# Performance work log

Measured on AMD Instinct MI355X. Metric: run time of the kernel, lower is better.

Reference implementation:

```python
"""Hybrid streaming-encoder trunk: 4 interleaved layers over a shared residual stream.

Layer i uses token mixer (i mod 3):
  0: chunked attention over a 9-chunk key band with learned clipped relative-position bias
  1: Griffin RG-LRU recurrent branch (causal depthwise conv + real-gated linear recurrence)
  2: forgetting attention (FoX): softmax attention with cumulative log-forget-gate bias
Each branch is Mamba-style widened: its single combined input projection also emits a
SiLU gate path that multiplies the branch output before the output projection.
Sandwich RMSNorm: x <- x + RMSNorm_post(mixer(RMSNorm_pre(x))).

Input  x: (BATCH, SEQ, D_MODEL) float32
Output  : (BATCH, SEQ, D_MODEL)
"""
import jax, jax.numpy as jnp
from jax import lax

D_MODEL = 2048
BATCH = 16
SEQ = 2048
DEPTH = 4

CHUNK = 64
N_MIXERS = 3
N_A = (DEPTH + 2) // 3
N_B = (DEPTH + 1) // 3
N_C = DEPTH // 3

A_HEADS = 16
A_HEAD_DIM = D_MODEL // A_HEADS
A_WIDTH = A_HEADS * A_HEAD_DIM
LEFT_CHUNKS = 8
BAND = (LEFT_CHUNKS + 1) * CHUNK
REL_CLIP = 256
N_REL = 2 * REL_CLIP + 1

RG_WIDTH = 5 * D_MODEL // 4
RG_BLOCKS = 16
RG_BLOCK = RG_WIDTH // RG_BLOCKS
CONV_WIDTH = 4
RG_C = 8.0

C_HEADS = 16
C_HEAD_DIM = D_MODEL // C_HEADS
C_WIDTH = C_HEADS * C_HEAD_DIM
Q_BLOCK = 128

RMS_EPS = 1e-6
NEG_INF = -1e30


def rmsnorm(x, g):
    xf = x.astype(jnp.float32)
    y = xf * lax.rsqrt(jnp.mean(xf * xf, axis=-1, keepdims=True) + RMS_EPS)
    return (y * g.astype(jnp.float32)).astype(x.dtype)


def chunked_rel_attention(q, k, v, rel_bias):
    """q,k,v: (B,S,H,dh); rel_bias: (H, N_REL). Each chunk attends to its own chunk and
    the LEFT_CHUNKS previous chunks (gathered key band of BAND frames)."""
    B, S, H, dh = q.shape
    n_chunks = S // CHUNK
    pad = LEFT_CHUNKS * CHUNK
    kp = jnp.pad(k, ((0, 0), (pad, 0), (0, 0), (0, 0)))
    vp = jnp.pad(v, ((0, 0), (pad, 0), (0, 0), (0, 0)))
    dist = pad + jnp.arange(CHUNK)[:, None] - jnp.arange(BAND)[None, :]
    idx = jnp.clip(dist, -REL_CLIP, REL_CLIP) + REL_CLIP
    bias = rel_bias.astype(jnp.float32)[:, idx]
    scale = A_HEAD_DIM ** -0.5
    band_offsets = jnp.arange(BAND)

    def one_chunk(c):
        start = c * CHUNK
        qb = lax.dynamic_slice_in_dim(q, start, CHUNK, axis=1)
        kb = lax.dynamic_slice_in_dim(kp, start, BAND, axis=1)
        vb = lax.dynamic_slice_in_dim(vp, start, BAND, axis=1)
        s = jnp.einsum('bqhd,bkhd->bhqk', qb, kb).astype(jnp.float32) * scale + bias
        valid = (start - pad + band_offsets) >= 0
        s = jnp.where(valid[None, None, None, :], s, NEG_INF)
        p = jax.nn.softmax(s, axis=-1).astype(vb.dtype)
        return jnp.einsum('bhqk,bkhd->bqhd', p, vb)

    out = lax.map(one_chunk, jnp.arange(n_chunks))
    return out.transpose(1, 0, 2, 3, 4).reshape(B, S, H * dh)


def mixer_a(h, w_in, rel_bias, w_out):
    B, S, _ = h.shape
    proj = jnp.einsum('bsd,de->bse', h, w_in)
    q, k, v, g = jnp.split(proj, 4, axis=-1)
    shp = (B, S, A_HEADS, A_HEAD_DIM)
    o = chunked_rel_attention(q.reshape(shp), k.reshape(shp), v.reshape(shp), rel_bias)
    return jnp.einsum('bse,ed->bsd', o * jax.nn.silu(g), w_out)


def causal_depthwise_conv(x, w, b):
    """x: (B,S,D); w: (CONV_WIDTH, D) taps; left-padded causal depthwise convolution."""
    S = x.shape[1]
    xp = jnp.pad(x, ((0, 0), (CONV_WIDTH - 1, 0), (0, 0)))
    y = xp[:, 0:S] * w[0]
    for t in range(1, CONV_WIDTH):
        y = y + xp[:, t:t + S] * w[t]
    return y + b


def rg_lru(x, w_a, b_a, w_x, b_x, lam):
    """Real-gated linear recurrent unit. x: (B,S,RG_WIDTH)."""
    B, S, _ = x.shape
    xf = x.astype(jnp.float32)
    xb = xf.reshape(B, S, RG_BLOCKS, RG_BLOCK)
    r = jax.nn.sigmoid(jnp.einsum('bsnd,nde->bsne', xb, w_a.astype(jnp.float32)) + b_a.astype(jnp.float32))
    i = jax.nn.sigmoid(jnp.einsum('bsnd,nde->bsne', xb, w_x.astype(jnp.float32)) + b_x.astype(jnp.float32))
    r = r.reshape(B, S, RG_WIDTH)
    i = i.reshape(B, S, RG_WIDTH)
    log_a = -RG_C * jax.nn.softplus(-lam.astype(jnp.float32)) * r
    a = jnp.exp(log_a)
    u = jnp.sqrt(-jnp.expm1(2.0 * log_a)) * (i * xf)

    def combine(left, right):
        a1, b1 = left
        a2, b2 = right
        return a1 * a2, a2 * b1 + b2

    _, hs = lax.associative_scan(combine, (a, u), axis=1)
    return hs.astype(x.dtype)


def mixer_b(h, w_in, conv_w, conv_b, gate_a_w, gate_a_b, gate_x_w, gate_x_b, lam, w_out):
    proj = jnp.einsum('bsd,de->bse', h, w_in)
    xr, g = jnp.split(proj, 2, axis=-1)
    xr = causal_depthwise_conv(xr, conv_w, conv_b)
    hr = rg_lru(xr, gate_a_w, gate_a_b, gate_x_w, gate_x_b, lam)
    return jnp.einsum('bse,ed->bsd', hr * jax.nn.silu(g), w_out)


def forgetting_attention(q, k, v, log_f):
    """q,k,v: (B,S,H,dh); log_f: (B,S,H) float32 log forget gates.
    logit[t,s] = q_t.k_s/sqrt(dh) + sum_{s<j<=t} log f_j, s <= t."""
    B, S, H, dh = q.shape
    n_blocks = S // Q_BLOCK
    cum = jnp.cumsum(log_f, axis=1).transpose(0, 2, 1)
    kpos = jnp.arange(S)
    scale = C_HEAD_DIM ** -0.5

    def one_block(blk):
        start = blk * Q_BLOCK
        qb = lax.dynamic_slice_in_dim(q, start, Q_BLOCK, axis=1)
        cq = lax.dynamic_slice_in_dim(cum, start, Q_BLOCK, axis=2)
        s = jnp.einsum('bqhd,bkhd->bhqk', qb, k).astype(jnp.float32) * scale
        s = s + (cq[..., :, None] - cum[..., None, :])
        qpos = start + jnp.arange(Q_BLOCK)
        s = jnp.where((kpos[None, :] <= qpos[:, None])[None, None], s, NEG_INF)
        p = jax.nn.softmax(s, axis=-1).astype(v.dtype)
        return jnp.einsum('bhqk,bkhd->bqhd', p, v)

    out = lax.map(one_block, jnp.arange(n_blocks))
    return out.transpose(1, 0, 2, 3, 4).reshape(B, S, H * dh)


def mixer_c(h, w_in, f_bias, w_out):
    B, S, _ = h.shape
    proj = jnp.einsum('bsd,de->bse', h, w_in)
    q, k, v, g, f_logit = jnp.split(proj, [C_WIDTH, 2 * C_WIDTH, 3 * C_WIDTH, 4 * C_WIDTH], axis=-1)
    shp = (B, S, C_HEADS, C_HEAD_DIM)
    log_f = jax.nn.log_sigmoid(f_logit.astype(jnp.float32) + f_bias.astype(jnp.float32))
    o = forgetting_attention(q.reshape(shp), k.reshape(shp), v.reshape(shp), log_f)
    return jnp.einsum('bse,ed->bsd', o * jax.nn.silu(g), w_out)


def _dense(k, shape, fan_in):
    return jax.random.normal(k, shape, jnp.float32) * (fan_in ** -0.5)


def setup_inputs(seed: int = 0) -> dict:
    key = jax.random.key(seed)
    ks = jax.random.split(key, 20)
    x = jax.random.normal(ks[0], (BATCH, SEQ, D_MODEL), jnp.float32)
    norm_pre = 1.0 + 0.02 * jax.random.normal(ks[1], (DEPTH, D_MODEL), jnp.float32)
    norm_post = 1.0 + 0.02 * jax.random.normal(ks[2], (DEPTH, D_MODEL), jnp.float32)
    a_w_in = _dense(ks[3], (N_A, D_MODEL, 4 * A_WIDTH), D_MODEL)
    a_rel_bias = 0.1 * jax.random.normal(ks[4], (N_A, A_HEADS, N_REL), jnp.float32)
    a_w_out = _dense(ks[5], (N_A, A_WIDTH, D_MODEL), A_WIDTH)
    b_w_in = _dense(ks[6], (N_B, D_MODEL, 2 * RG_WIDTH), D_MODEL)
    b_conv_w = _dense(ks[7], (N_B, CONV_WIDTH, RG_WIDTH), CONV_WIDTH)
    b_conv_b = 0.01 * jax.random.normal(ks[8], (N_B, RG_WIDTH), jnp.float32)
    b_gate_a_w = _dense(ks[9], (N_B, RG_BLOCKS, RG_BLOCK, RG_BLOCK), RG_BLOCK)
    b_gate_a_b = 0.01 * jax.random.normal(ks[10], (N_B, RG_BLOCKS, RG_BLOCK), jnp.float32)
    b_gate_x_w = _dense(ks[11], (N_B, RG_BLOCKS, RG_BLOCK, RG_BLOCK), RG_BLOCK)
    b_gate_x_b = 0.01 * jax.random.normal(ks[12], (N_B, RG_BLOCKS, RG_BLOCK), jnp.float32)
    u = jax.random.uniform(ks[13], (N_B, RG_WIDTH), jnp.float32, minval=0.9, maxval=0.999)
    a0 = u ** (1.0 / RG_C)
    b_lambda = jnp.log(a0) - jnp.log1p(-a0)
    b_w_out = _dense(ks[14], (N_B, RG_WIDTH, D_MODEL), RG_WIDTH)
    c_w_in = _dense(ks[15], (N_C, D_MODEL, 4 * C_WIDTH + C_HEADS), D_MODEL)
    c_f_bias = 3.0 + 0.5 * jax.random.normal(ks[16], (N_C, C_HEADS), jnp.float32)
    c_w_out = _dense(ks[17], (N_C, C_WIDTH, D_MODEL), C_WIDTH)
    return {"x": x, "norm_pre": norm_pre, "norm_post": norm_post,
            "a_w_in": a_w_in, "a_rel_bias": a_rel_bias, "a_w_out": a_w_out,
            "b_w_in": b_w_in, "b_conv_w": b_conv_w, "b_conv_b": b_conv_b,
            "b_gate_a_w": b_gate_a_w, "b_gate_a_b": b_gate_a_b,
            "b_gate_x_w": b_gate_x_w, "b_gate_x_b": b_gate_x_b,
            "b_lambda": b_lambda, "b_w_out": b_w_out,
            "c_w_in": c_w_in, "c_f_bias": c_f_bias, "c_w_out": c_w_out}


def reference(x, norm_pre, norm_post, a_w_in, a_rel_bias, a_w_out, b_w_in, b_conv_w, b_conv_b,
              b_gate_a_w, b_gate_a_b, b_gate_x_w, b_gate_x_b, b_lambda, b_w_out,
              c_w_in, c_f_bias, c_w_out):
    for i in range(DEPTH):
        m = i % N_MIXERS
        j = i // N_MIXERS
        h = rmsnorm(x, norm_pre[i])
        if m == 0:
            y = mixer_a(h, a_w_in[j], a_rel_bias[j], a_w_out[j])
        elif m == 1:
            y = mixer_b(h, b_w_in[j], b_conv_w[j], b_conv_b[j], b_gate_a_w[j], b_gate_a_b[j],
                        b_gate_x_w[j], b_gate_x_b[j], b_lambda[j], b_w_out[j])
        else:
            y = mixer_c(h, c_w_in[j], c_f_bias[j], c_w_out[j])
        x = x + rmsnorm(y, norm_post[i])
    return x
```

## Files before the change

### kernel.hip

```cpp
#include <hip/hip_runtime.h>
#include <hip/hip_cooperative_groups.h>
#include <cstdio>
#include <cstdint>
namespace cg = cooperative_groups;
namespace pg8 {
#define PG8_LAS __attribute__((address_space(3)))
typedef unsigned short bf16_t;
typedef short bf16x8 __attribute__((ext_vector_type(8)));
typedef float f32x4 __attribute__((ext_vector_type(4)));
typedef unsigned u32x4 __attribute__((ext_vector_type(4)));
constexpr int BM = 256, BK = 64, HALF = 128, HTB = HALF * BK * 2  , STAGE_BYTES = 8 * HTB, NXCD = 8, WGM = 8;

__host__ __device__ __forceinline__ int lds_byte(int r, int c) { const int st = (r >> 4) * 2 + (c >> 5), rr = r & 15, cc = c & 31, ob = rr * 64 + cc * 2; return st * 1024 + (ob ^ (((ob >> 9) & 1) << 5)); }
__host__ __device__ __forceinline__ void stage_rc(int b, int& R, int& C) { const int st = b / 1024, sb = b % 1024, swz = sb ^ (((sb >> 9) & 1) << 5); R = (st >> 1) * 16 + swz / 64; C = (st & 1) * 32 + (swz % 64) / 2; }
__host__ __device__ __forceinline__ int perm32(int rho) { const int n = rho >> 4, i = rho & 15; return 8 * (i >> 2) + 4 * n + (i & 3); }

struct Unit { int pm, pn; };
struct Gemm { const bf16_t* A; const bf16_t* Bt; int M, N, K; };

struct StaticOrder {
    int nM, nN, nwg, G, c;
    __host__ __device__ void init(int M, int N, int G_, int c_) { nM = M / BM; nN = N / BM; nwg = nM * nN; G = G_; c = c_; }
    __host__ __device__ bool next(int i, Unit& u) const {
        const long L = (long)i * G + c; if (L >= nwg) return false;
// ... 147 lines not shown
constexpr int LDS_BYTES = 147456;
constexpr int NPHASE = 17;

struct Params { const float* in[18]; float* out; unsigned char* ws; int ph_lo, ph_hi; };

__device__ __forceinline__ unsigned pk2(float a, float b) { const bf16v2 v = __builtin_convertvector((f32x2){a, b}, bf16v2); return __builtin_bit_cast(unsigned, v); }
__device__ __forceinline__ float bflo(unsigned w) { return __uint_as_float(w << 16); }
__device__ __forceinline__ float bfhi(unsigned w) { return __uint_as_float(w & 0xffff0000u); }
__device__ __forceinline__ float wave_sum(float v) {
#pragma unroll
    for (int o = 1; o < 64; o <<= 1) v += __shfl_xor(v, o);
    return v;
}
__device__ __forceinline__ float fast_sigmoid(float z) { return __builtin_amdgcn_rcpf(1.0f + __builtin_amdgcn_exp2f(-LOG2E * z)); }

namespace pg8 {
struct EpiProj {
    static constexpr bool PERM = true, AFTER_DRAIN = false;
    bf16_t* O; int ldc; int q_end; float qscale; int g_begin;
    __device__ __forceinline__ void operator()(const f32x4 (&acc)[2][2][4][2], const Unit& u, int wr, int wc, int fr, int fq) const {
        const int row0 = u.pm * BM + wr * 64 + fr; const int colt = u.pn * BM;
        const int col0 = colt + wc * 32 + 8 * fq;
        const bool is_g = colt >= g_begin; const float sc = colt < q_end ? qscale : 1.0f;
#pragma unroll
        for (int ai = 0; ai < 2; ++ai)
#pragma unroll
            for (int m = 0; m < 4; ++m) { bf16_t* rowp = O + (size_t)(row0 + ai * HALF + m * 16) * ldc + col0;
#pragma unroll
                for (int bj = 0; bj < 2; ++bj) { f32x4 v0 = acc[ai][bj][m][0] * sc, v1 = acc[ai][bj][m][1] * sc;
                    if (is_g) {
#pragma unroll
                        for (int j = 0; j < 4; ++j) { v0[j] = v0[j] * __builtin_amdgcn_rcpf(1.0f + __builtin_amdgcn_exp2f(-1.4426950408889634f * v0[j])); v1[j] = v1[j] * __builtin_amdgcn_rcpf(1.0f + __builtin_amdgcn_exp2f(-1.4426950408889634f * v1[j])); } }
                    u32x4 w; w.x = cvt_pk_bf16(v0[0], v0[1]); w.y = cvt_pk_bf16(v0[2], v0[3]); w.z = cvt_pk_bf16(v1[0], v1[1]); w.w = cvt_pk_bf16(v1[2], v1[3]);
                    *(u32x4*)(rowp + bj * HALF) = w; } }
    }
};
}

__device__ __forceinline__ void transpose_item(const float* W, int ldw, int nblk, int K, bf16_t* WT, LAS float* scr, int item, int lane) {
    const int kb = item / nblk, nb = item - kb * nblk, k0 = 64 * kb, n0 = 32 * nb;
#pragma unroll 8
    for (int i = 0; i < 32; ++i) { const int kk = 2 * i + (lane >> 5); scr[kk * 33 + (lane & 31)] = W[(size_t)(k0 + kk) * ldw + n0 + (lane & 31)]; }
    asm volatile("s_waitcnt lgkmcnt(0)" ::: "memory");
    const int c = lane & 7;
#pragma unroll
    for (int j = 0; j < 4; ++j) { const int n = (lane >> 3) + 8 * j; const LAS float* s = scr + (8 * c) * 33 + n;
        u32x4 o; o.x = pk2(s[0 * 33], s[1 * 33]); o.y = pk2(s[2 * 33], s[3 * 33]); o.z = pk2(s[4 * 33], s[5 * 33]); o.w = pk2(s[6 * 33], s[7 * 33]);
        *(u32x4*)(WT + (size_t)(n0 + n) * K + k0 + 8 * c) = o; }
    asm volatile("s_waitcnt lgkmcnt(0)" ::: "memory");
}
__device__ __forceinline__ void norm_row_to_bf16(const float* xrow, const float* g, bf16_t* orow, int lane) {
    f32x4 v[8]; float s = 0.f;
#pragma unroll
    for (int j = 0; j < 8; ++j) { v[j] = ((const f32x4*)xrow)[lane + 64 * j]; s += (v[j].x * v[j].x + v[j].y * v[j].y) + (v[j].z * v[j].z + v[j].w * v[j].w); }
    const float rstd = 1.0f / sqrtf(wave_sum(s) * (1.0f / DM) + RMS_EPS);
#pragma unroll
    for (int j = 0; j < 8; ++j) { const f32x4 gg = ((const f32x4*)g)[lane + 64 * j]; const f32x4 o = v[j] * rstd * gg;
        u32x2 w; w.x = pk2(o.x, o.y); w.y = pk2(o.z, o.w); ((u32x2*)orow)[lane + 64 * j] = w; }
}
__device__ __forceinline__ void prologue_phase(const Params& p, LAS unsigned char* L, int G, int blk, int wave, int lane) {
    LAS float* scr = (LAS float*)(L + wave * 16384);
    const int gw = blk * 8 + wave, NGW = G * 8;
    unsigned char* ws = p.ws;
    constexpr int I_AIN = 32 * 256, I_AOUT = 32 * 64, I_BIN = 32 * 160, I_BOUT = 40 * 64, I_CIN = 32 * 256, I_COUT = 32 * 64;
    constexpr int NITEMS = 2 * I_AIN + 2 * I_AOUT + I_BIN + I_BOUT + I_CIN + I_COUT;
    for (int it = gw; it < NITEMS; it += NGW) {
        int r = it;
        if (r < I_AIN) { transpose_item(p.in[3], NA, 256, DM, (bf16_t*)(ws + WS_WA_IN), scr, r, lane); continue; } r -= I_AIN;
        if (r < I_AOUT) { transpose_item(p.in[5], DM, 64, DM, (bf16_t*)(ws + WS_WA_OUT), scr, r, lane); continue; } r -= I_AOUT;
        if (r < I_BIN) { transpose_item(p.in[6], NBP, 160, DM, (bf16_t*)(ws + WS_WB_IN), scr, r, lane); continue; } r -= I_BIN;
        if (r < I_BOUT) { transpose_item(p.in[14], DM, 64, RGW, (bf16_t*)(ws + WS_WB_OUT), scr, r, lane); continue; } r -= I_BOUT;
        if (r < I_CIN) { transpose_item(p.in[15], NCF, 256, DM, (bf16_t*)(ws + WS_WC_IN), scr, r, lane); continue; } r -= I_CIN;
        if (r < I_COUT) { transpose_item(p.in[17], DM, 64, DM, (bf16_t*)(ws + WS_WC_OUT), scr, r, lane); continue; } r -= I_COUT;
        if (r < I_AIN) { transpose_item(p.in[3] + (size_t)DM * NA, NA, 256, DM, (bf16_t*)(ws + WS_WA_IN + 32 * MiB), scr, r, lane); continue; } r -= I_AIN;
        transpose_item(p.in[5] + (size_t)DM * DM, DM, 64, DM, (bf16_t*)(ws + WS_WA_OUT + 8 * MiB), scr, r, lane);
    }
    for (int it = gw * 64 + lane; it < 2 * 16 * 10 * 5 * 64; it += NGW * 64) { const int l = it & 63, f = it >> 6, ks = f % 5, ct = (f / 5) % 10, nb = (f / 50) % 16, gate = f / 800;
        const float* src = (gate ? p.in[11] : p.in[9]) + (size_t)nb * 25600 + (32 * ks + 8 * (l >> 4)) * 160 + ct * 16 + (l & 15);
        u32x4 o; o.x = pk2(src[0], src[160]); o.y = pk2(src[320], src[480]); o.z = pk2(src[640], src[800]); o.w = pk2(src[960], src[1120]);
        *(u32x4*)(ws + WS_GW + (size_t)it * 16) = o; }
    bf16_t* HB = (bf16_t*)(ws + WS_ACT);
    for (int m = gw; m < MTOK; m += NGW) norm_row_to_bf16(p.in[0] + (size_t)m * DM, p.in[1], HB + (size_t)m * DM, lane);
}

__device__ __forceinline__ void row_phase(const float* Y, const float* xin, float* xout, const float* gpost, const float* gpre, bf16_t* HB,
                                          const float* wf, const float* fbias, float* LOGF, int gw, int NGW, int lane) {
    for (int m = gw; m < MTOK; m += NGW) {
        const f32x4* yr = (const f32x4*)(Y + (size_t)m * DM); const f32x4* xr = (const f32x4*)(xin + (size_t)m * DM); f32x4* orow = (f32x4*)(xout + (size_t)m * DM);
        f32x4 v[8]; float s = 0.f;
#pragma unroll
        for (int j = 0; j < 8; ++j) { v[j] = yr[lane + 64 * j]; s += (v[j].x * v[j].x + v[j].y * v[j].y) + (v[j].z * v[j].z + v[j].w * v[j].w); }
        const float rstd_y = 1.0f / sqrtf(wave_sum(s) * (1.0f / DM) + RMS_EPS);
        float s2 = 0.f;
#pragma unroll
        for (int j = 0; j < 8; ++j) { const f32x4 gg = ((const f32x4*)gpost)[lane + 64 * j]; const f32x4 xx = xr[lane + 64 * j];
            v[j] = xx + v[j] * rstd_y * gg; orow[lane + 64 * j] = v[j];
            s2 += (v[j].x * v[j].x + v[j].y * v[j].y) + (v[j].z * v[j].z + v[j].w * v[j].w); }
        if (gpre) {
            const float rstd = 1.0f / sqrtf(wave_sum(s2) * (1.0f / DM) + RMS_EPS);
#pragma unroll
            for (int j = 0; j < 8; ++j) { const f32x4 gg = ((const f32x4*)gpre)[lane + 64 * j]; v[j] = v[j] * rstd * gg;
                u32x2 w; w.x = pk2(v[j].x, v[j].y); w.y = pk2(v[j].z, v[j].w); ((u32x2*)(HB + (size_t)m * DM))[lane + 64 * j] = w; }
            if (wf) {
                f32x4 a0 = {0.f, 0.f, 0.f, 0.f}, a1 = a0, a2 = a0, a3 = a0;
#pragma unroll
                for (int j = 0; j < 8; ++j)
#pragma unroll
                    for (int e = 0; e < 4; ++e) { const f32x4* wp = (const f32x4*)(wf + (size_t)(4 * lane + 256 * j + e) * NCF); const float hv = v[j][e];
                        a0 += wp[0] * hv; a1 += wp[1] * hv; a2 += wp[2] * hv; a3 += wp[3] * hv; }
                float mine = 0.f;
#pragma unroll
                for (int q = 0; q < 4; ++q) { const float t0 = wave_sum(a0[q]), t1 = wave_sum(a1[q]), t2 = wave_sum(a2[q]), t3 = wave_sum(a3[q]);
                    mine = lane == q ? t0 : mine; mine = lane == 4 + q ? t1 : mine; mine = lane == 8 + q ? t2 : mine; mine = lane == 12 + q ? t3 : mine; }
                if (lane < 16) { const float z = mine + fbias[lane]; const float lf = fminf(z, 0.f) - log1pf(expf(-fabsf(z))); LOGF[(size_t)m * 16 + lane] = lf; }
            }
        }
    }
}

__device__ __forceinline__ void cumsum_phase(const float* LOGF, float* CUMB, LAS float* sc, int G, int blk, int tid) {
    const int lane = tid & 63, wave = tid >> 6;
    for (int bh = blk; bh < NBATCH * NHEAD; bh += G) {
        const int b = bh >> 4, hh = bh & 15; const int t0 = 4 * tid;
        float v[4];
#pragma unroll
        for (int e = 0; e < 4; ++e) v[e] = LOGF[((size_t)(b * SEQ + t0 + e)) * 16 + hh];
        v[1] += v[0]; v[2] += v[1]; v[3] += v[2];
        float incl = v[3];
#pragma unroll
        for (int o = 1; o < 64; o <<= 1) { const float t = __shfl_up(incl, o); if (lane >= o) incl += t; }
        if (lane == 63) sc[wave] = incl;
        __syncthreads();
        float woff = 0.f;
        for (int i = 0; i < wave; ++i) woff += sc[i];
        const float excl = incl - v[3] + woff;
        f32x4 o; o.x = -(excl + v[0]) * LOG2E; o.y = -(excl + v[1]) * LOG2E; o.z = -(excl + v[2]) * LOG2E; o.w = -(excl + v[3]) * LOG2E;
        *(f32x4*)(CUMB + (size_t)bh * SEQ + t0) = o;
        __syncthreads();
    }
}

__device__ __forceinline__ unsigned off_b(unsigned row, unsigned ch) { return 256u * row + 16u * (ch ^ (((row & 3u) << 2) | ((row >> 2) & 3u))); }
#define MFMA32(a, b, c) __builtin_amdgcn_mfma_f32_32x32x16_bf16((a), (b), (c), 0, 0, 0)
template <int MODE>
__device__ __forceinline__ void attn_phase(LAS unsigned char* L, const bf16_t* PROJ, bf16_t* ACT, const float* bias_src, int G, int blk, const int tid) {
    const int  lane = tid & 63, w = __builtin_amdgcn_readfirstlane(tid >> 6), c = lane & 31, hi = lane >> 5;
    LAS float* T = (LAS float*)(L + 65536);
    const int srow = tid >> 4, sch = tid & 15;
    const unsigned soff0 = off_b(srow, sch), soff1 = off_b(srow + 32, sch);
    const unsigned kaddr = 256u * c + 16u * ((unsigned)hi ^ (((c & 3u) << 2) | ((c >> 2) & 3u)));
    const unsigned blk16 = (lane >> 4) & 1, q4 = (lane & 15) >> 2, p4 = lane & 3;
    const unsigned vbase0 = 256u * (4u * hi + q4) + 8u * (p4 & 1u);
    const unsigned vb = 64u * q4 + 16u * (((2u * blk16 + (p4 >> 1)) ^ (unsigned)hi));
    unsigned va[4][2];
#pragma unroll
    for (int db = 0; db < 4; ++db)
#pragma unroll
        for (int t = 0; t < 2; ++t) va[db][t] = vbase0 + (vb ^ (unsigned)(64 * db + 32 * t)) + 2048u * t;
    for (int unit = blk; unit < NBATCH * NHEAD * 8; unit += G) {
        const int bh = unit & 255, qb = unit >> 8, b = bh >> 4, h = bh & 15;
        __syncthreads();
        if (MODE == 0) { for (int i = tid; i < 639; i += 512) { int d = i - 63; d = d < -256 ? -256 : (d > 256 ? 256 : d); T[i] = bias_src[h * NREL + d + 256] * LOG2E; } }
        else { for (int i = tid; i < (qb + 1) * 256; i += 512) T[i] = bias_src[(size_t)bh * SEQ + i]; }
        const int qrow = qb * 256 + w * 32 + c;
        const bf16_t* qp = PROJ + (size_t)(b * SEQ + qrow) * NA + h * HD + 8 * hi;
        bf16x8 qf[8];
#pragma unroll
        for (int s = 0; s < 8; ++s) qf[s] = *(const bf16x8*)(qp + 16 * s);
        const int kt_hi = 4 * qb + 3, kt_lo = MODE == 0 ? (4 * qb - 8 > 0 ? 4 * qb - 8 : 0) : 0;
        const int cw = 4 * qb + (w >> 1);
        const bf16_t* kg = PROJ + (size_t)(b * SEQ + srow) * NA + DM + h * HD + sch * 8;
        u32x4 st0, st1, st2, st3;
        { const bf16_t* g0 = kg + (size_t)kt_lo * 64 * NA;
          st0 = *(const u32x4*)g0; st1 = *(const u32x4*)(g0 + (size_t)32 * NA); st2 = *(const u32x4*)(g0 + DM); st3 = *(const u32x4*)(g0 + (size_t)32 * NA + DM); }
        *(LAS u32x4*)(L + soff0) = st0; *(LAS u32x4*)(L + soff1) = st1; *(LAS u32x4*)(L + 32768 + soff0) = st2; *(LAS u32x4*)(L + 32768 + soff1) = st3;
        f32x16 o0, o1, o2, o3;
#pragma unroll
        for (int r = 0; r < 16; ++r) { o0[r] = 0.f; o1[r] = 0.f; o2[r] = 0.f; o3[r] = 0.f; }
        float mrun = -1e30f, lrun = 0.f;
        __syncthreads();
        int cur = 0;
        for (int kt = kt_lo; kt <= kt_hi; ++kt) {
            const bool more = kt < kt_hi;
            if (more) { const bf16_t* g0 = kg + (size_t)(kt + 1) * 64 * NA;
                st0 = *(const u32x4*)g0; st1 = *(const u32x4*)(g0 + (size_t)32 * NA); st2 = *(const u32x4*)(g0 + DM); st3 = *(const u32x4*)(g0 + (size_t)32 * NA + DM); }
            const bool active = MODE == 0 ? (kt >= cw - 8 && kt <= cw) : (kt <= cw);
            if (active) {
                LAS unsigned char* Kb = L + cur * 16384; LAS unsigned char* Vb = L + 32768 + cur * 16384;
                f32x16 s0, s1;
                if (MODE == 0) { const int base = qrow - kt * 64 + 63 - 4 * hi;
#pragma unroll
                    for (int r = 0; r < 16; ++r) { const int cr = (r & 3) + 8 * (r >> 2); s0[r] = T[base - cr]; s1[r] = T[base - 32 - cr]; } }
                else { const int base = kt * 64 + 4 * hi;
#pragma unroll
                    for (int r = 0; r < 16; ++r) { const int cr = (r & 3) + 8 * (r >> 2); s0[r] = T[base + cr]; s1[r] = T[base + 32 + cr]; } }
#pragma unroll
                for (int s = 0; s < 8; ++s) { const unsigned a = kaddr ^ (unsigned)(s << 5);
                    const bf16x8 k0 = *(const LAS bf16x8*)(Kb + a); const bf16x8 k1 = *(const LAS bf16x8*)(Kb + a + 8192);
                    s0 = MFMA32(k0, qf[s], s0); s1 = MFMA32(k1, qf[s], s1); if (s & 1) __builtin_amdgcn_sched_barrier(0); }
                if (MODE == 1 && kt == cw) {
                    const int rel = qrow - kt * 64 - 4 * hi;
#pragma unroll
                    for (int r = 0; r < 16; ++r) { const int cr = (r & 3) + 8 * (r >> 2);
                        s0[r] = cr <= rel ? s0[r] : -__builtin_inff(); s1[r] = cr + 32 <= rel ? s1[r] : -__builtin_inff(); } }
                float mx = fmaxf(s0[0], s1[0]);
#pragma unroll
                for (int r = 1; r < 16; ++r) mx = fmaxf(mx, fmaxf(s0[r], s1[r]));
                mx = fmaxf(mx, __shfl_xor(mx, 32));
                const float mn = fmaxf(mrun, mx), alpha = __builtin_amdgcn_exp2f(mrun - mn); mrun = mn;
                float ps = 0.f;
#pragma unroll
                for (int r = 0; r < 16; ++r) { s0[r] = __builtin_amdgcn_exp2f(s0[r] - mn); s1[r] = __builtin_amdgcn_exp2f(s1[r] - mn); ps += s0[r] + s1[r]; }
                lrun = lrun * alpha + ps;
                o0 *= alpha; o1 *= alpha; o2 *= alpha; o3 *= alpha;
                bf16x8 pb[4];
#pragma unroll
                for (int ks = 0; ks < 2; ++ks) { u32x4 a, bq;
                    a.x = pk2(s0[8 * ks + 0], s0[8 * ks + 1]); a.y = pk2(s0[8 * ks + 2], s0[8 * ks + 3]); a.z = pk2(s0[8 * ks + 4], s0[8 * ks + 5]); a.w = pk2(s0[8 * ks + 6], s0[8 * ks + 7]);
                    bq.x = pk2(s1[8 * ks + 0], s1[8 * ks + 1]); bq.y = pk2(s1[8 * ks + 2], s1[8 * ks + 3]); bq.z = pk2(s1[8 * ks + 4], s1[8 * ks + 5]); bq.w = pk2(s1[8 * ks + 6], s1[8 * ks + 7]);
                    pb[ks] = __builtin_bit_cast(bf16x8, a); pb[2 + ks] = __builtin_bit_cast(bf16x8, bq); }
#define PV_STEP(OD, DB) _Pragma("unroll") for (int ks = 0; ks < 4; ++ks) { \
                    const s16x4 lo = __builtin_amdgcn_ds_read_tr16_b64_v4i16((LAS s16x4*)(Vb + va[DB][0] + 4096 * ks)); \
                    const s16x4 hh = __builtin_amdgcn_ds_read_tr16_b64_v4i16((LAS s16x4*)(Vb + va[DB][1] + 4096 * ks)); \
                    const bf16x8 vf = __builtin_shufflevector(lo, hh, 0, 1, 2, 3, 4, 5, 6, 7); OD = MFMA32(vf, pb[ks], OD); }
                __builtin_amdgcn_sched_barrier(0); PV_STEP(o0, 0) __builtin_amdgcn_sched_barrier(0); PV_STEP(o1, 1) __builtin_amdgcn_sched_barrier(0); PV_STEP(o2, 2) __builtin_amdgcn_sched_barrier(0); PV_STEP(o3, 3) __builtin_amdgcn_sched_barrier(0);
#undef PV_STEP
            }
            if (more) { LAS unsigned char* Kn = L + (cur ^ 1) * 16384; LAS unsigned char* Vn = L + 32768 + (cur ^ 1) * 16384;
                *(LAS u32x4*)(Kn + soff0) = st0; *(LAS u32x4*)(Kn + soff1) = st1; *(LAS u32x4*)(Vn + soff0) = st2; *(LAS u32x4*)(Vn + soff1) = st3; }
            __syncthreads();
            cur ^= 1;
        }
        lrun += __shfl_xor(lrun, 32);
        const float inv = 1.0f / lrun;
        const bf16_t* gp = PROJ + (size_t)(b * SEQ + qrow) * NA + 3 * DM + h * HD + 4 * hi;
        bf16_t* op = ACT + (size_t)(b * SEQ + qrow) * DM + h * HD + 4 * hi;
#define O_STORE(OD, DB) _Pragma("unroll") for (int g4 = 0; g4 < 4; ++g4) { const u32x2 sg = *(const u32x2*)(gp + 32 * DB + 8 * g4); \
            u32x2 ov; ov.x = pk2(OD[4 * g4 + 0] * inv * bflo(sg.x), OD[4 * g4 + 1] * inv * bfhi(sg.x)); ov.y = pk2(OD[4 * g4 + 2] * inv * bflo(sg.y), OD[4 * g4 + 3] * inv * bfhi(sg.y)); \
            *(u32x2*)(op + 32 * DB + 8 * g4) = ov; }
        O_STORE(o0, 0) O_STORE(o1, 1) O_STORE(o2, 2) O_STORE(o3, 3)
#undef O_STORE
    }
}

#define MFMA16(a, b, c) __builtin_amdgcn_mfma_f32_16x16x32_bf16((a), (b), (c), 0, 0, 0)
constexpr int XC_LD = 168, LA_LD = 164;
__device__ __forceinline__ void rglru_phase(LAS unsigned char* L, const bf16_t* PROJ, bf16_t* ACT, const float* conv_w, const float* conv_b, const bf16x8* GW, const float* gab,
                                            const float* gxb, const float* lam, int G, int blk, const int tid) {
    const int  lane = tid & 63, w = __builtin_amdgcn_readfirstlane(tid >> 6), fr = lane & 15, fq = lane >> 4;
    LAS bf16_t* XC = (LAS bf16_t*)L;
    LAS float* LA = (LAS float*)(L + 21504);
    LAS float* LU = (LAS float*)(L + 21504 + 41984);
    LAS float* CW = (LAS float*)(L + 21504 + 2 * 41984);
    for (int unit = blk; unit < NBATCH * 16; unit += G) {
        const int b = unit >> 4, nb = unit & 15, ch0 = nb * 160;
        __syncthreads();
        for (int i = tid; i < 800; i += 512) { const int j = i / 160, ch = i - j * 160; CW[i] = j < 4 ? conv_w[j * RGW + ch0 + ch] : conv_b[ch0 + ch]; }
        bf16x8 wa0[5], wx0[5], wa1[5], wx1[5];
        const int col0 = w * 16 + fr, col1 = (8 + (w >> 2)) * 16 + fr;
        { const bf16x8* ga0 = GW + ((size_t)((0 * 16 + nb) * 10 + w) * 5) * 64 + lane; const bf16x8* gx0 = GW + ((size_t)((1 * 16 + nb) * 10 + w) * 5) * 64 + lane;
          const bf16x8* ga1 = GW + ((size_t)((0 * 16 + nb) * 10 + 8 + (w >> 2)) * 5) * 64 + lane; const bf16x8* gx1 = GW + ((size_t)((1 * 16 + nb) * 10 + 8 + (w >> 2)) * 5) * 64 + lane;
#pragma unroll
          for (int ks = 0; ks < 5; ++ks) { wa0[ks] = ga0[ks * 64]; wx0[ks] = gx0[ks * 64]; wa1[ks] = ga1[ks * 64]; wx1[ks] = gx1[ks * 64]; } }
        const float ba0 = gab[ch0 + col0], bx0 = gxb[ch0 + col0], ba1 = gab[ch0 + col1], bx1 = gxb[ch0 + col1];
        const float l0 = lam[ch0 + col0], l1 = lam[ch0 + col1];
        const float sp0 = -8.0f * LOG2E * (fmaxf(-l0, 0.f) + log1pf(expf(-fabsf(l0)))), sp1 = -8.0f * LOG2E * (fmaxf(-l1, 0.f) + log1pf(expf(-fabsf(l1))));
        float hstate = 0.f;
        __syncthreads();
        for (int chunk = 0; chunk < SEQ / 64; ++chunk) {
            const int t0 = chunk * 64;
#pragma unroll
            for (int it = 0; it < 5; ++it) { const int i = tid + 512 * it, t = i / 40, c4 = (i - t * 40) * 4;
                f32x4 acc = *(const LAS f32x4*)(CW + 640 + c4);
#pragma unroll
                for (int j = 0; j < 4; ++j) { const int tt = t0 + t - 3 + j;
                    if (tt >= 0) { const u32x2 xv = *(const u32x2*)(PROJ + (size_t)(b * SEQ + tt) * NBP + ch0 + c4); const f32x4 cw4 = *(const LAS f32x4*)(CW + j * 160 + c4);
                        acc.x += bflo(xv.x) * cw4.x; acc.y += bfhi(xv.x) * cw4.y; acc.z += bflo(xv.y) * cw4.z; acc.w += bfhi(xv.y) * cw4.w; } }
                u32x2 o; o.x = pk2(acc.x, acc.y); o.y = pk2(acc.z, acc.w); *(LAS u32x2*)(XC + t * XC_LD + c4) = o; }
            __syncthreads();
#define GATE_TILE(RT, COL, WA, WX, BA, BX, SP) { f32x4 aa = {0.f, 0.f, 0.f, 0.f}, ax = {0.f, 0.f, 0.f, 0.f}; \
                _Pragma("unroll") for (int ks = 0; ks < 5; ++ks) { const bf16x8 af = *(const LAS bf16x8*)(XC + ((RT) * 16 + fr) * XC_LD + 32 * ks + 8 * fq); aa = MFMA16(af, WA[ks], aa); ax = MFMA16(af, WX[ks], ax); } \
                _Pragma("unroll") for (int rg = 0; rg < 4; ++rg) { const int t = (RT) * 16 + fq * 4 + rg; \
                    const float r = fast_sigmoid(aa[rg] + BA), ig = fast_sigmoid(ax[rg] + BX); const float a = __builtin_amdgcn_exp2f(SP * r); \
                    const float xv = __uint_as_float((unsigned)XC[t * XC_LD + (COL)] << 16); const float u = sqrtf(fmaxf(1.0f - a * a, 0.f)) * ig * xv; \
                    LA[t * LA_LD + (COL)] = a; LU[t * LA_LD + (COL)] = u; } }
#pragma unroll
            for (int rt = 0; rt < 4; ++rt) GATE_TILE(rt, col0, wa0, wx0, ba0, bx0, sp0)
            GATE_TILE((w & 3), col1, wa1, wx1, ba1, bx1, sp1)
#undef GATE_TILE
            __syncthreads();
            if (tid < 160) {
#pragma unroll 8
                for (int t = 0; t < 64; ++t) { hstate = LA[t * LA_LD + tid] * hstate + LU[t * LA_LD + tid]; LU[t * LA_LD + tid] = hstate; }
            }
            __syncthreads();
#pragma unroll
            for (int it = 0; it < 5; ++it) { const int i = tid + 512 * it, t = i / 40, c4 = (i - t * 40) * 4;
                const f32x4 hv = *(const LAS f32x4*)(LU + t * LA_LD + c4);
                const u32x2 sg = *(const u32x2*)(PROJ + (size_t)(b * SEQ + t0 + t) * NBP + RGW + ch0 + c4);
                u32x2 o; o.x = pk2(hv.x * bflo(sg.x), hv.y * bfhi(sg.x)); o.y = pk2(hv.z * bflo(sg.y), hv.w * bfhi(sg.y));
                *(u32x2*)(ACT + (size_t)(b * SEQ + t0 + t) * RGW + ch0 + c4) = o; }
        }
    }
}

#define XB_TMO      128
#define XB_XCNT(j)  (256  + 64 * (j))
#define XB_XSUB(j)  (1280 + 64 * (j))
#define XB_XGEN(j)  (2304 + 64 * (j))
#define XB_TOP      3328
#define XB_TOPGEN   3392
#define XCD_BAR_WORDS 3456
#define XB_SPIN_CAP (1u << 18)

__device__ __forceinline__ unsigned xb_ld(unsigned* p)              { return __hip_atomic_load(p, __ATOMIC_RELAXED, __HIP_MEMORY_SCOPE_AGENT); }
__device__ __forceinline__ unsigned xb_add(unsigned* p, unsigned v) { return __hip_atomic_fetch_add(p, v, __ATOMIC_RELAXED, __HIP_MEMORY_SCOPE_AGENT); }
__device__ __forceinline__ unsigned xb_xcc_id() { return (unsigned)__builtin_amdgcn_s_getreg((3 << 11) | 20) & 0xFu; }
#define XB_SPIN(cond, bar) do { unsigned _sp = 0; while (cond) { __builtin_amdgcn_s_sleep(1); \
    if ((++_sp & 255u) == 0u) { if (xb_ld(&(bar)[XB_TMO])) break; if (_sp > XB_SPIN_CAP) { atomicAdd(&(bar)[XB_TMO], 1u); break; } } } } while (0)

struct XcdBarrier {
    unsigned* bar; unsigned x;
    volatile LAS unsigned* st;
};

__device__ __forceinline__ XcdBarrier xcd_barrier_post(unsigned* bar, volatile LAS unsigned* st) {
    XcdBarrier b; b.bar = bar; b.x = xb_xcc_id(); b.st = st;
    if (threadIdx.x == 0) (void)xb_add(&bar[XB_XCNT(b.x)], 1u);
    return b;
}
__device__ __forceinline__ void xcd_barrier_complete(unsigned* bar, unsigned x, unsigned& nloc, unsigned& nx) {
    const unsigned G = gridDim.x * gridDim.y * gridDim.z;
    unsigned sum, cnt, mine, sp = 0u;
    for (;;) {
        sum = 0u; cnt = 0u; mine = 0u;
#pragma unroll
        for (unsigned j = 0; j < 16; ++j) { const unsigned c = xb_ld(&bar[XB_XCNT(j)]); sum += c; cnt += (c > 0u) ? 1u : 0u; mine = (j == x) ? c : mine; }
        if (sum == G) break;
        __builtin_amdgcn_s_sleep(1);
        if ((++sp & 255u) == 0u) { if (xb_ld(&bar[XB_TMO])) break; if (sp > XB_SPIN_CAP) { atomicAdd(&bar[XB_TMO], 1u); break; } }
    }
    nloc = mine > 0u ? mine : 1u; nx = cnt > 0u ? cnt : 1u;
}

__device__ __forceinline__ void xcd_barrier(const XcdBarrier& b) {
    asm volatile("s_waitcnt vmcnt(0)" ::: "memory");
    __syncthreads();
    if (threadIdx.x == 0) {
        unsigned* bar = b.bar;
        __builtin_amdgcn_s_waitcnt(0);
        unsigned nloc = b.st[0], nx = b.st[1];
        if (nloc == 0u) { xcd_barrier_complete(bar, b.x, nloc, nx); b.st[0] = nloc; b.st[1] = nx; }
        const unsigned old = xb_add(&bar[XB_XSUB(b.x)], 1u);
        const unsigned gen = old / nloc;
        if (old + 1u == (gen + 1u) * nloc) {
            __builtin_amdgcn_fence(__ATOMIC_RELEASE, "agent");
            asm volatile("s_waitcnt vmcnt(0)" ::: "memory");
            const unsigned og = xb_add(&bar[XB_TOP], 1u);
            const unsigned tg = og / nx;
            if (og + 1u == (tg + 1u) * nx) xb_add(&bar[XB_TOPGEN], 1u);
            else XB_SPIN(xb_ld(&bar[XB_TOPGEN]) == tg, bar);
            __builtin_amdgcn_fence(__ATOMIC_ACQUIRE, "agent");
            xb_add(&bar[XB_XGEN(b.x)], 1u);
            asm volatile("s_waitcnt vmcnt(0)" ::: "memory");
        } else {
            XB_SPIN(xb_ld(&bar[XB_XGEN(b.x)]) == gen, bar);
            __builtin_amdgcn_fence(__ATOMIC_ACQUIRE, "agent");
            asm volatile("s_waitcnt vmcnt(0)" ::: "memory");
        }
    }
    __syncthreads();
}

#ifndef MK_LAUNCHES
#define MK_LAUNCHES 1
#endif
#ifndef PROBE_REPEAT_MASK
#define PROBE_REPEAT_MASK 0x0
#endif
__global__ void __launch_bounds__(512, 2) hybrid_trunk_mega(Params p) {
// ... 89 lines not shown
```

Baseline: 7.925 ms.

## Software-pipeline K/V LDS reads with MFMAs and add lazy softmax rescaling in attention

Restructures the attention inner loop so K and V fragment LDS reads are double-buffered in registers and interleaved with QK and PV MFMAs through sched_group_barrier, and moves the global prefetch of the next tile to after the QK block. It adds a lazy online-softmax rescale that only updates the running max when it grows by more than 8 in log2 units, which skips the alpha multiply on most tiles. It also remaps work units for G==256 so the blocks on each XCD share batch-heads, and reverses the relative-bias table so lookups use ascending addresses. Register pressure goes up, and the lazy max lets the exponentials reach up to 2^8, which can slightly change the bf16 rounding of P.

```diff
diff --git a/kernel.hip b/kernel.hip
--- a/kernel.hip
+++ b/kernel.hip
@@ -323,15 +323,14 @@
     const unsigned blk16 = (lane >> 4) & 1, q4 = (lane & 15) >> 2, p4 = lane & 3;
     const unsigned vbase0 = 256u * (4u * hi + q4) + 8u * (p4 & 1u);
     const unsigned vb = 64u * q4 + 16u * (((2u * blk16 + (p4 >> 1)) ^ (unsigned)hi));
-    unsigned va[4][2];
-#pragma unroll
-    for (int db = 0; db < 4; ++db)
-#pragma unroll
-        for (int t = 0; t < 2; ++t) va[db][t] = vbase0 + (vb ^ (unsigned)(64 * db + 32 * t)) + 2048u * t;
-    for (int unit = blk; unit < NBATCH * NHEAD * 8; unit += G) {
-        const int bh = unit & 255, qb = unit >> 8, b = bh >> 4, h = bh & 15;
+    const int nit = G == 256 ? 8 : (NBATCH * NHEAD * 8 + G - 1) / G;
+    for (int it = 0; it < nit; ++it) {
+        int bh, qb;
+        if (G == 256) { const int x = blk & 7, j = blk >> 3; bh = x * 32 + it * 4 + (j >> 3); qb = (j + it) & 7; }
+        else { const int unit = it * G + blk; if (unit >= NBATCH * NHEAD * 8) break; bh = unit & 255; qb = unit >> 8; }
+        const int b = bh >> 4, h = bh & 15;
         __syncthreads();
-        if (MODE == 0) { for (int i = tid; i < 639; i += 512) { int d = i - 63; d = d < -256 ? -256 : (d > 256 ? 256 : d); T[i] = bias_src[h * NREL + d + 256] * LOG2E; } }
+        if (MODE == 0) { for (int i = tid; i < 639; i += 512) { int d = 575 - i; d = d < -256 ? -256 : (d > 256 ? 256 : d); T[i] = bias_src[h * NREL + d + 256] * LOG2E; } }
         else { for (int i = tid; i < (qb + 1) * 256; i += 512) T[i] = bias_src[(size_t)bh * SEQ + i]; }
         const int qrow = qb * 256 + w * 32 + c;
         const bf16_t* qp = PROJ + (size_t)(b * SEQ + qrow) * NA + h * HD + 8 * hi;
@@ -349,26 +348,51 @@
 #pragma unroll
         for (int r = 0; r < 16; ++r) { o0[r] = 0.f; o1[r] = 0.f; o2[r] = 0.f; o3[r] = 0.f; }
         float mrun = -1e30f, lrun = 0.f;
+#pragma unroll
+        for (int s = 0; s < 8; ++s) asm volatile("" : "+v"(qf[s]));
         __syncthreads();
         int cur = 0;
         for (int kt = kt_lo; kt <= kt_hi; ++kt) {
             const bool more = kt < kt_hi;
-            if (more) { const bf16_t* g0 = kg + (size_t)(kt + 1) * 64 * NA;
+#define PREFETCH_NEXT() if (more) { const bf16_t* g0 = kg + (size_t)(kt + 1) * 64 * NA; \
                 st0 = *(const u32x4*)g0; st1 = *(const u32x4*)(g0 + (size_t)32 * NA); st2 = *(const u32x4*)(g0 + DM); st3 = *(const u32x4*)(g0 + (size_t)32 * NA + DM); }
             const bool active = MODE == 0 ? (kt >= cw - 8 && kt <= cw) : (kt <= cw);
             if (active) {
                 LAS unsigned char* Kb = L + cur * 16384; LAS unsigned char* Vb = L + 32768 + cur * 16384;
+                unsigned kaddr_t = kaddr, vb_t = vb; asm volatile("" : "+v"(kaddr_t), "+v"(vb_t));
+                unsigned va[4][2];
+#pragma unroll
+                for (int db = 0; db < 4; ++db)
+#pragma unroll
+                    for (int t = 0; t < 2; ++t) va[db][t] = vbase0 + (vb_t ^ (unsigned)(64 * db + 32 * t)) + 2048u * t;
                 f32x16 s0, s1;
-                if (MODE == 0) { const int base = qrow - kt * 64 + 63 - 4 * hi;
-#pragma unroll
-                    for (int r = 0; r < 16; ++r) { const int cr = (r & 3) + 8 * (r >> 2); s0[r] = T[base - cr]; s1[r] = T[base - 32 - cr]; } }
+                if (MODE == 0) { const LAS float* tb = T + (575 - (qrow - kt * 64) + 4 * hi);
+#pragma unroll
+                    for (int r = 0; r < 16; ++r) { const int cr = (r & 3) + 8 * (r >> 2); s0[r] = tb[cr]; s1[r] = tb[32 + cr]; } }
                 else { const int base = kt * 64 + 4 * hi;
 #pragma unroll
                     for (int r = 0; r < 16; ++r) { const int cr = (r & 3) + 8 * (r >> 2); s0[r] = T[base + cr]; s1[r] = T[base + 32 + cr]; } }
-#pragma unroll
-                for (int s = 0; s < 8; ++s) { const unsigned a = kaddr ^ (unsigned)(s << 5);
-                    const bf16x8 k0 = *(const LAS bf16x8*)(Kb + a); const bf16x8 k1 = *(const LAS bf16x8*)(Kb + a + 8192);
-                    s0 = MFMA32(k0, qf[s], s0); s1 = MFMA32(k1, qf[s], s1); if (s & 1) __builtin_amdgcn_sched_barrier(0); }
+#define KLOAD(D0, D1, S) { const unsigned a_ = kaddr_t ^ (unsigned)((S) << 5); D0 = *(const LAS bf16x8*)(Kb + a_); D1 = *(const LAS bf16x8*)(Kb + a_ + 8192); }
+#define QK2(A0, A1, B0, B1, S) { s0 = MFMA32(A0, qf[S], s0); s1 = MFMA32(A1, qf[S], s1); s0 = MFMA32(B0, qf[(S) + 1], s0); s1 = MFMA32(B1, qf[(S) + 1], s1); }
+#define VLOAD(DST, DB) { _Pragma("unroll") for (int ks = 0; ks < 4; ++ks) { \
+                    const s16x4 lo = __builtin_amdgcn_ds_read_tr16_b64_v4i16((LAS s16x4*)(Vb + va[DB][0] + 4096 * ks)); \
+                    const s16x4 hh = __builtin_amdgcn_ds_read_tr16_b64_v4i16((LAS s16x4*)(Vb + va[DB][1] + 4096 * ks)); \
+                    DST[ks] = __builtin_shufflevector(lo, hh, 0, 1, 2, 3, 4, 5, 6, 7); } }
+#define PV4(OD, SRC) { _Pragma("unroll") for (int ks = 0; ks < 4; ++ks) OD = MFMA32(SRC[ks], pb[ks], OD); }
+#define SGB_DS_MFMA(NDS) { __builtin_amdgcn_sched_group_barrier(0x100, NDS, 0); __builtin_amdgcn_sched_group_barrier(0x008, 4, 0); }
+                bf16x8 ka0, ka1, ka2, ka3, kb0, kb1, kb2, kb3, vA[4], vB[4];
+                KLOAD(ka0, ka1, 0) KLOAD(ka2, ka3, 1)
+                __builtin_amdgcn_sched_barrier(0);
+                KLOAD(kb0, kb1, 2) KLOAD(kb2, kb3, 3) QK2(ka0, ka1, ka2, ka3, 0) SGB_DS_MFMA(4)
+                __builtin_amdgcn_sched_barrier(0);
+                KLOAD(ka0, ka1, 4) KLOAD(ka2, ka3, 5) QK2(kb0, kb1, kb2, kb3, 2) SGB_DS_MFMA(4)
+                __builtin_amdgcn_sched_barrier(0);
+                KLOAD(kb0, kb1, 6) KLOAD(kb2, kb3, 7) QK2(ka0, ka1, ka2, ka3, 4) SGB_DS_MFMA(4)
+                __builtin_amdgcn_sched_barrier(0);
+                VLOAD(vA, 0) QK2(kb0, kb1, kb2, kb3, 6) SGB_DS_MFMA(8)
+                __builtin_amdgcn_sched_barrier(0);
+                PREFETCH_NEXT()
+                __builtin_amdgcn_sched_barrier(0);
                 if (MODE == 1 && kt == cw) {
                     const int rel = qrow - kt * 64 - 4 * hi;
 #pragma unroll
@@ -378,25 +402,36 @@
 #pragma unroll
                 for (int r = 1; r < 16; ++r) mx = fmaxf(mx, fmaxf(s0[r], s1[r]));
                 mx = fmaxf(mx, __shfl_xor(mx, 32));
-                const float mn = fmaxf(mrun, mx), alpha = __builtin_amdgcn_exp2f(mrun - mn); mrun = mn;
+                if (!__all(mx <= mrun + 8.0f)) {
+                    const float mn = fmaxf(mrun, mx), alpha = __builtin_amdgcn_exp2f(mrun - mn); mrun = mn;
+                    lrun *= alpha; o0 *= alpha; o1 *= alpha; o2 *= alpha; o3 *= alpha; }
                 float ps = 0.f;
 #pragma unroll
-                for (int r = 0; r < 16; ++r) { s0[r] = __builtin_amdgcn_exp2f(s0[r] - mn); s1[r] = __builtin_amdgcn_exp2f(s1[r] - mn); ps += s0[r] + s1[r]; }
-                lrun = lrun * alpha + ps;
-                o0 *= alpha; o1 *= alpha; o2 *= alpha; o3 *= alpha;
+                for (int r = 0; r < 16; ++r) { s0[r] = __builtin_amdgcn_exp2f(s0[r] - mrun); s1[r] = __builtin_amdgcn_exp2f(s1[r] - mrun); ps += s0[r] + s1[r]; }
+                lrun += ps;
                 bf16x8 pb[4];
 #pragma unroll
                 for (int ks = 0; ks < 2; ++ks) { u32x4 a, bq;
                     a.x = pk2(s0[8 * ks + 0], s0[8 * ks + 1]); a.y = pk2(s0[8 * ks + 2], s0[8 * ks + 3]); a.z = pk2(s0[8 * ks + 4], s0[8 * ks + 5]); a.w = pk2(s0[8 * ks + 6], s0[8 * ks + 7]);
                     bq.x = pk2(s1[8 * ks + 0], s1[8 * ks + 1]); bq.y = pk2(s1[8 * ks + 2], s1[8 * ks + 3]); bq.z = pk2(s1[8 * ks + 4], s1[8 * ks + 5]); bq.w = pk2(s1[8 * ks + 6], s1[8 * ks + 7]);
                     pb[ks] = __builtin_bit_cast(bf16x8, a); pb[2 + ks] = __builtin_bit_cast(bf16x8, bq); }
-#define PV_STEP(OD, DB) _Pragma("unroll") for (int ks = 0; ks < 4; ++ks) { \
-                    const s16x4 lo = __builtin_amdgcn_ds_read_tr16_b64_v4i16((LAS s16x4*)(Vb + va[DB][0] + 4096 * ks)); \
-                    const s16x4 hh = __builtin_amdgcn_ds_read_tr16_b64_v4i16((LAS s16x4*)(Vb + va[DB][1] + 4096 * ks)); \
-                    const bf16x8 vf = __builtin_shufflevector(lo, hh, 0, 1, 2, 3, 4, 5, 6, 7); OD = MFMA32(vf, pb[ks], OD); }
-                __builtin_amdgcn_sched_barrier(0); PV_STEP(o0, 0) __builtin_amdgcn_sched_barrier(0); PV_STEP(o1, 1) __builtin_amdgcn_sched_barrier(0); PV_STEP(o2, 2) __builtin_amdgcn_sched_barrier(0); PV_STEP(o3, 3) __builtin_amdgcn_sched_barrier(0);
-#undef PV_STEP
+                __builtin_amdgcn_sched_barrier(0);
+                VLOAD(vB, 1) PV4(o0, vA) SGB_DS_MFMA(8)
+                __builtin_amdgcn_sched_barrier(0);
+                VLOAD(vA, 2) PV4(o1, vB) SGB_DS_MFMA(8)
+                __builtin_amdgcn_sched_barrier(0);
+                VLOAD(vB, 3) PV4(o2, vA) SGB_DS_MFMA(8)
+                __builtin_amdgcn_sched_barrier(0);
+                PV4(o3, vB)
+                __builtin_amdgcn_sched_barrier(0);
+#undef KLOAD
+#undef QK2
+#undef VLOAD
+#undef PV4
+#undef SGB_DS_MFMA
             }
+            if (!active) { PREFETCH_NEXT() }
+#undef PREFETCH_NEXT
             if (more) { LAS unsigned char* Kn = L + (cur ^ 1) * 16384; LAS unsigned char* Vn = L + 32768 + (cur ^ 1) * 16384;
                 *(LAS u32x4*)(Kn + soff0) = st0; *(LAS u32x4*)(Kn + soff1) = st1; *(LAS u32x4*)(Vn + soff0) = st2; *(LAS u32x4*)(Vn + soff1) = st3; }
             __syncthreads();
```

Measured after the change: 7.725 ms. 1.03x faster.
